# Kernel tuning notes

Measured on AMD Instinct MI355X. Metric: run time of the kernel, lower is better.

## Reference

```python
import jax
import jax.numpy as jnp
from jax import lax
import numpy as np

D_MODEL = 1024
BATCH = 2
SEQ = 8192
DEPTH = 4
DEC_BATCH = 8
DEC_SEQ = 16
PAST_LEN = 2048

CHUNK = 64
QBLOCK = 128
RMS_EPS = 1e-6
NEG_BIG = -1e30

RWKV_HEADS = 8
RWKV_HEAD_DIM = 64
RWKV_WIDTH = RWKV_HEADS * RWKV_HEAD_DIM
DECAY_LORA = 64
AAA_LORA = 64
RWKV_SHIFT_WIDTH = 3 * RWKV_WIDTH + DECAY_LORA + AAA_LORA
GN_EPS = 64e-5

MLA_HEADS = 8
MLA_NOPE = 64
MLA_ROPE = 32
MLA_V = 64
MLA_Q_LORA = 384
MLA_KV_LORA = 256
MLA_WIDTH = MLA_HEADS * MLA_V
ROPE_THETA = 10000.0

SB_HEADS = 8
SB_HEAD_DIM = 64
SB_WIDTH = SB_HEADS * SB_HEAD_DIM

N_BRANCH = 3
IN_SIZES = (RWKV_SHIFT_WIDTH, RWKV_WIDTH, MLA_Q_LORA, MLA_KV_LORA, MLA_ROPE, MLA_WIDTH,
            SB_WIDTH, SB_WIDTH, SB_WIDTH, SB_WIDTH, N_BRANCH * D_MODEL)
D_IN = (RWKV_SHIFT_WIDTH + RWKV_WIDTH + MLA_Q_LORA + MLA_KV_LORA + MLA_ROPE + MLA_WIDTH
        + 4 * SB_WIDTH + N_BRANCH * D_MODEL)
RWKV_SIZES = (RWKV_WIDTH, RWKV_WIDTH, RWKV_WIDTH, DECAY_LORA, AAA_LORA)


def _split(x, sizes):
    return jnp.split(x, np.cumsum(sizes)[:-1].tolist(), axis=-1)


def rms_norm(x, g, eps=RMS_EPS):
    xf = x.astype(jnp.float32)
    return xf * lax.rsqrt(jnp.mean(xf * xf, axis=-1, keepdims=True) + eps) * g.astype(jnp.float32)


def rope(x, pos):
    half = MLA_ROPE // 2
    inv = ROPE_THETA ** (-jnp.arange(half, dtype=jnp.float32) / half)
    ang = pos.astype(jnp.float32)[..., None] * inv
    cos, sin = jnp.cos(ang), jnp.sin(ang)
    x1, x2 = x[..., :half], x[..., half:]
    return jnp.concatenate([x1 * cos - x2 * sin, x1 * sin + x2 * cos], axis=-1)


def sweep_queries(fn, q, q_pos):
    T = q.shape[1]
    if T <= QBLOCK or T % QBLOCK:
        return fn(q, q_pos)
    nb = T // QBLOCK
    qb = jnp.moveaxis(q.reshape(q.shape[0], nb, QBLOCK, *q.shape[2:]), 1, 0)
    pb = q_pos.reshape(nb, QBLOCK)
    ob = lax.map(lambda args: fn(args[0], args[1]), (qb, pb))
    return jnp.moveaxis(ob, 0, 1).reshape(q.shape[0], T, *ob.shape[3:])


def chunk_softmax_attn(q, k, v, q_pos, k_pos):
    s = jnp.einsum('bqhd,bshd->bhqs', q, k).astype(jnp.float32) * (q.shape[-1] ** -0.5)
    mask = (k_pos // CHUNK)[None, :] <= (q_pos // CHUNK)[:, None]
    p = jax.nn.softmax(jnp.where(mask, s, NEG_BIG), axis=-1)
    return jnp.einsum('bhqs,bshd->bqhd', p, v.astype(jnp.float32))


def stick_breaking_attn(q, k, v, q_pos, k_pos):
    z = jnp.einsum('bqhd,bshd->bhqs', q, k).astype(jnp.float32) * (q.shape[-1] ** -0.5)
    mask = k_pos[None, :] < q_pos[:, None]
    log_1mb = jnp.where(mask, jax.nn.log_sigmoid(-z), 0.0)
    suffix = lax.cumsum(log_1mb, axis=3, reverse=True) - log_1mb
    a = jnp.where(mask, jnp.exp(jax.nn.log_sigmoid(z) + suffix), 0.0)
    return jnp.einsum('bhqs,bshd->bqhd', a, v.astype(jnp.float32))


def rwkv7_branch(p_shift, past_shift, S0, P, l):
    B, T, _ = p_shift.shape
    H, N = RWKV_HEADS, RWKV_HEAD_DIM
    prev = jnp.concatenate([past_shift.astype(p_shift.dtype), p_shift[:, :-1]], axis=1)
    xs = p_shift + (prev - p_shift) * P['rwkv_mu'][l]
    r, k, v, wd, ad = _split(xs, RWKV_SIZES)
    w_log = -jax.nn.softplus(-(P['rwkv_w0'][l] + jnp.tanh(wd) @ P['rwkv_w_up'][l])) - 0.5
    a = jax.nn.sigmoid(P['rwkv_a0'][l] + ad @ P['rwkv_a_up'][l])
    hd = lambda t: t.astype(jnp.float32).reshape(B, T, H, N)
    r, k, v, a = hd(r), hd(k), hd(v), hd(a)
    decay = jnp.exp(-jnp.exp(hd(w_log)))
    kk = k * P['rwkv_k_k'][l].reshape(H, N)
    kk = kk / jnp.maximum(jnp.sqrt(jnp.sum(kk * kk, axis=-1, keepdims=True)), 1e-12)
    k = k * (1.0 + (a - 1.0) * P['rwkv_k_a'][l].reshape(H, N))

    def step(S, inp):
        r_t, w_t, k_t, v_t, kk_t, a_t = inp
        sa = jnp.einsum('bhij,bhj->bhi', S, -kk_t)
        S = (S * w_t[:, :, None, :] + sa[..., :, None] * (kk_t * a_t)[..., None, :]
             + v_t[..., :, None] * k_t[..., None, :])
        return S, jnp.einsum('bhij,bhj->bhi', S, r_t)

    S_fin, ys = lax.scan(step, S0.astype(jnp.float32),
                         tuple(jnp.moveaxis(t, 1, 0) for t in (r, decay, k, v, kk, a)))
    y = jnp.moveaxis(ys, 0, 1)
    mu = jnp.mean(y, axis=-1, keepdims=True)
    var = jnp.mean(jnp.square(y - mu), axis=-1, keepdims=True)
    y = ((y - mu) * lax.rsqrt(var + GN_EPS)).reshape(B, T, RWKV_WIDTH) * P['rwkv_gn_g'][l] + P['rwkv_gn_b'][l]
    bonus = jnp.sum(r * k * P['rwkv_r_k'][l].reshape(H, N), axis=-1, keepdims=True) * v
    return y + bonus.reshape(B, T, RWKV_WIDTH), S_fin, p_shift[:, -1:]


def mla_branch(cq_raw, ckv_raw, kr_raw, past_ckv, past_kr, q_pos, k_pos, P, l):
    B, T, _ = cq_raw.shape
    q = (rms_norm(cq_raw, P['mla_q_norm'][l]) @ P['mla_w_uq'][l]).reshape(B, T, MLA_HEADS, MLA_NOPE + MLA_ROPE)
    q_nope = rms_norm(q[..., :MLA_NOPE], P['mla_qn_nope'][l])
    q_rope = rope(rms_norm(q[..., MLA_NOPE:], P['mla_qn_rope'][l]), q_pos[:, None])
    c_kv = rms_norm(ckv_raw, P['mla_kv_norm'][l])
    k_rope = rope(rms_norm(kr_raw, P['mla_kn_rope'][l]), q_pos)
    ckv_all = jnp.concatenate([past_ckv, c_kv], axis=1)
    kr_all = jnp.concatenate([past_kr, k_rope], axis=1)
    S = ckv_all.shape[1]
    kv = (ckv_all @ P['mla_w_ukv'][l]).reshape(B, S, MLA_HEADS, MLA_NOPE + MLA_V)
    k_nope = rms_norm(kv[..., :MLA_NOPE], P['mla_kn_nope'][l])
    v = kv[..., MLA_NOPE:]
    k = jnp.concatenate([k_nope, jnp.broadcast_to(kr_all[:, :, None, :].astype(jnp.float32),
                                                  (B, S, MLA_HEADS, MLA_ROPE))], axis=-1)
    qf = jnp.concatenate([q_nope, q_rope], axis=-1)
    o = sweep_queries(lambda qb, pb: chunk_softmax_attn(qb, k, v, pb, k_pos), qf, q_pos)
    return o.reshape(B, T, MLA_WIDTH), c_kv, k_rope


def sb_branch(q_raw, k_raw, v_raw, past_k, past_v, q_pos, k_pos):
    B, T, _ = q_raw.shape
    q = q_raw.reshape(B, T, SB_HEADS, SB_HEAD_DIM)
    k_new = k_raw.reshape(B, T, SB_HEADS, SB_HEAD_DIM)
    v_new = v_raw.reshape(B, T, SB_HEADS, SB_HEAD_DIM)
    k_all = jnp.concatenate([past_k, k_new], axis=1)
    v_all = jnp.concatenate([past_v, v_new], axis=1)
    o = sweep_queries(lambda qb, pb: stick_breaking_attn(qb, k_all, v_all, pb, k_pos), q, q_pos)
    return o.reshape(B, T, SB_WIDTH), k_new, v_new


def layer(x, c, q_pos, past, P, l):
    S0, shift0, ckv0, kr0, k0, v0 = past
    past_len = ckv0.shape[1]
    k_pos = jnp.concatenate([jnp.arange(past_len, dtype=jnp.int32), q_pos])
    mod = jax.nn.silu(c.astype(jnp.float32)) @ P['w_ada'][l] + P['b_ada'][l]
    shift, scale, gate = jnp.split(mod[:, None, :], 3, axis=-1)
    h = rms_norm(x, P['norm_g'][l]) * (1.0 + scale) + shift
    proj = h @ P['w_in'][l]
    pr, zA, cq, ckv, kr, zB, sq, sk, sv, zC, gates = _split(proj, IN_SIZES)
    yA, S1, shift1 = rwkv7_branch(pr, shift0, S0, P, l)
    yB, ckv1, kr1 = mla_branch(cq, ckv, kr, ckv0, kr0, q_pos, k_pos, P, l)
    yC, k1, v1 = sb_branch(sq, sk, sv, k0, v0, q_pos, k_pos)
    gA, gB, gC = jnp.split(jax.nn.sigmoid(gates), 3, axis=-1)
    merged = (gA * ((yA * jax.nn.silu(zA)) @ P['w_br_rwkv'][l])
              + gB * ((yB * jax.nn.silu(zB)) @ P['w_br_mla'][l])
              + gC * ((yC * jax.nn.silu(zC)) @ P['w_br_sb'][l]))
    x = x + gate * (merged @ P['w_out'][l])
    return x, (S1, shift1, ckv1, kr1, k1, v1)


def trunk(x, c, q_pos, pasts, P):
    new = []
    for l in range(DEPTH):
        x, st = layer(x, c, q_pos, pasts[l], P, l)
        new.append(st)
    stacked = [jnp.stack([st[i] for st in new], axis=0) for i in range(6)]
    return x, stacked


def setup_inputs(seed: int = 0) -> dict:
    key = jax.random.key(seed)
    ks = iter(jax.random.split(key, 48))
    f32 = jnp.float32

    def nrm(shape, scale=1.0):
        return jax.random.normal(next(ks), shape, f32) * scale

    def gain(shape):
        return 1.0 + nrm(shape, 0.05)

    D, L = D_MODEL, DEPTH
    return {
        'x_prompt': nrm((BATCH, SEQ, D)),
        'x_sample': nrm((DEC_BATCH, DEC_SEQ, D)),
        'state_rwkv_wkv': nrm((L, DEC_BATCH, RWKV_HEADS, RWKV_HEAD_DIM, RWKV_HEAD_DIM), 0.5),
        'state_rwkv_shift': nrm((L, DEC_BATCH, 1, RWKV_SHIFT_WIDTH)),
        'cache_mla_ckv': nrm((L, DEC_BATCH, PAST_LEN, MLA_KV_LORA)),
        'cache_mla_krope': nrm((L, DEC_BATCH, PAST_LEN, MLA_ROPE)),
        'cache_sb_k': nrm((L, DEC_BATCH, PAST_LEN, SB_HEADS, SB_HEAD_DIM)),
        'cache_sb_v': nrm((L, DEC_BATCH, PAST_LEN, SB_HEADS, SB_HEAD_DIM)),
        'c_prompt': nrm((BATCH, D)),
        'c_sample': nrm((DEC_BATCH, D)),
        'w_ada': nrm((L, D, 3 * D), 0.5 * D ** -0.5),
        'b_ada': nrm((L, 3 * D), 0.02),
        'norm_g': gain((L, D)),
        'w_in': nrm((L, D, D_IN), D ** -0.5),
        'rwkv_mu': jax.random.uniform(next(ks), (L, RWKV_SHIFT_WIDTH), f32),
        'rwkv_w0': nrm((L, RWKV_WIDTH), 0.5),
        'rwkv_w_up': nrm((L, DECAY_LORA, RWKV_WIDTH), 0.5 * DECAY_LORA ** -0.5),
        'rwkv_a0': nrm((L, RWKV_WIDTH), 0.5),
        'rwkv_a_up': nrm((L, AAA_LORA, RWKV_WIDTH), 0.5 * AAA_LORA ** -0.5),
        'rwkv_k_k': 0.85 + nrm((L, RWKV_WIDTH), 0.05),
        'rwkv_k_a': gain((L, RWKV_WIDTH)),
        'rwkv_r_k': nrm((L, RWKV_WIDTH), 0.1),
        'rwkv_gn_g': gain((L, RWKV_WIDTH)),
        'rwkv_gn_b': nrm((L, RWKV_WIDTH), 0.02),
        'w_br_rwkv': nrm((L, RWKV_WIDTH, D), RWKV_WIDTH ** -0.5),
        'mla_q_norm': gain((L, MLA_Q_LORA)),
        'mla_w_uq': nrm((L, MLA_Q_LORA, MLA_HEADS * (MLA_NOPE + MLA_ROPE)), MLA_Q_LORA ** -0.5),
        'mla_kv_norm': gain((L, MLA_KV_LORA)),
        'mla_w_ukv': nrm((L, MLA_KV_LORA, MLA_HEADS * (MLA_NOPE + MLA_V)), MLA_KV_LORA ** -0.5),
# ... rest of the reference not shown
```

## Files before the change

### kernel.hip

```cpp
#include <hip/hip_runtime.h>
#include <hip/hip_cooperative_groups.h>
#include <cstdio>
namespace cg = cooperative_groups;

#ifndef MULTI
#define MULTI 0
#endif

typedef unsigned short u16;
typedef __attribute__((ext_vector_type(8))) short bf16x8;
typedef __attribute__((ext_vector_type(16))) float f32x16;
typedef __attribute__((ext_vector_type(2))) __bf16 bf2_t;
typedef __attribute__((ext_vector_type(2))) float f2_t;
typedef __attribute__((ext_vector_type(4))) unsigned u32x4;
typedef __attribute__((ext_vector_type(2))) unsigned u32x2;
typedef __attribute__((ext_vector_type(4))) float f32x4v;
#define DI __device__ __forceinline__
#define MFMA32(a, b, c) __builtin_amdgcn_mfma_f32_32x32x16_bf16((a), (b), (c), 0, 0, 0)

constexpr int D = 1024, NL = 4, NP = 16384, NS = 128, NT = NP + NS, TP = 8192, TS = 16, PAST = 2048, SK = 2064;
constexpr int NKV = NP + 8 * SK;
constexpr int DIN = 8480;
constexpr float RMS_EPS = 1e-6f, GN_EPS = 64e-5f;
constexpr float LOG2E = 1.4426950408889634f;
// ... 554 lines not shown
      gemm_mainloop(acc, (const u16*)(p.ws + W_QN) + (size_t)m0 * 384, 384, (const u16*)(p.ws + W_WUQT) + ((size_t)l * 768 + nt * 128) * 384, 384, 384, smem);
      if (nt < 4) {
        const int head = nt * 2 + wn;
        float g0 = p.in[29][l * 64 + r] * QSCALE_MLA, g1 = p.in[29][l * 64 + 32 + r] * QSCALE_MLA;
#pragma unroll
        for (int bm = 0; bm < 2; bm++)
#pragma unroll
          for (int i = 0; i < 16; i++) {
            float a = acc[bm][0][i], b = acc[bm][1][i];
            float ss = red32(a * a + b * b); float rstd = rsqrtf(ss * (1.f / 64.f) + RMS_EPS);
            int row = m0 + wm * 64 + bm * 32 + crow(i, hl);
            u16* q = QF + (size_t)row * 768 + head * 96;
            q[r] = f2bf(a * rstd * g0); q[32 + r] = f2bf(b * rstd * g1);
          }
      } else {
        float g = p.in[30][l * 32 + r] * QSCALE_MLA;
#pragma unroll
        for (int bm = 0; bm < 2; bm++)
#pragma unroll
          for (int bn = 0; bn < 2; bn++)
#pragma unroll
            for (int i = 0; i < 16; i++) {
              const int head = (nt - 4) * 4 + wn * 2 + bn;
              float a = acc[bm][bn][i];
              float ss = red32(a * a); float rstd = rsqrtf(ss * (1.f / 32.f) + RMS_EPS);
              float xn = a * rstd * g; float pt = __shfl_xor(xn, 16);
              int row = m0 + wm * 64 + bm * 32 + crow(i, hl);
              const float* rp = rope + pos_of(row) * 32;
              float cs = rp[r & 15], sn = rp[16 + (r & 15)];
              float o = (r & 16) ? (pt * sn + xn * cs) : (xn * cs - pt * sn);
              QF[(size_t)row * 768 + head * 96 + 64 + r] = f2bf(o);
            }
      }
    } else {
      const int q = t - nQ, mt = q % 257, head = q / 257, m0 = mt * 128;
      gemm_mainloop(acc, (const u16*)(p.ws + W_CKVN) + (size_t)m0 * 256, 256, (const u16*)(p.ws + W_WUKVT) + ((size_t)l * 1024 + head * 128) * 256, 256, 256, smem);
      if (wn == 0) {
        float g0 = p.in[31][l * 64 + r], g1 = p.in[31][l * 64 + 32 + r];
#pragma unroll
        for (int bm = 0; bm < 2; bm++)
#pragma unroll
          for (int i = 0; i < 16; i++) {
            float a = acc[bm][0][i], b = acc[bm][1][i];
            float ss = red32(a * a + b * b); float rstd = rsqrtf(ss * (1.f / 64.f) + RMS_EPS);
            int krow = m0 + wm * 64 + bm * 32 + crow(i, hl);
            u16* k = KF + (size_t)krow * 768 + head * 96;
            k[r] = f2bf(a * rstd * g0); k[32 + r] = f2bf(b * rstd * g1);
          }
      } else {
#pragma unroll
        for (int bm = 0; bm < 2; bm++)
#pragma unroll
          for (int bn = 0; bn < 2; bn++)
#pragma unroll
            for (int g4 = 0; g4 < 4; g4++) {
              int krow = m0 + wm * 64 + bm * 32 + 8 * g4 + 4 * hl, d = bn * 32 + r;
              uint2 o; o.x = pk2(acc[bm][bn][4 * g4], acc[bm][bn][4 * g4 + 1]); o.y = pk2(acc[bm][bn][4 * g4 + 2], acc[bm][bn][4 * g4 + 3]);
              *(uint2*)(VT + vt_off(krow, head, d)) = o;
            }
      }
    }
  }
}

template <int DK, bool SB>
DI void attn_task(const u16* __restrict__ Qp, int qstride, int nq_valid, const u16* __restrict__ Kp, int kstride,
                  const u16* __restrict__ Vtp, int vstride, int nkeys, int qpos0,
                  const u16* __restrict__ Zp, u16* __restrict__ Yp, unsigned char* smem) {
  constexpr int KS = DK / 16, KSTR = DK + 8, KCH = DK / 8, NKL = 64 * KCH / 256;
  u16* sK = (u16*)smem; u16* sV = sK + 64 * KSTR;
  const int tid = TIDX(), lane = tid & 63, wave = tid >> 6, r = lane & 31, hl = lane >> 5;
  const int slot = wave * 32 + r;
  const bool wave_active = wave * 32 < nq_valid;
  const int qpos = qpos0 + slot;
  bf16x8 qf[KS];
  {
    const u16* qrow = Qp + (size_t)(slot < nq_valid ? slot : 0) * qstride + hl * 8;
#pragma unroll
    for (int ks = 0; ks < KS; ks++) qf[ks] = *(const bf16x8*)(qrow + ks * 16);
  }
  f32x16 O[2];
#pragma unroll
  for (int b = 0; b < 2; b++)
#pragma unroll
    for (int i = 0; i < 16; i++) O[b][i] = 0.f;
  float m_run = -1e30f, l_run = 0.f, R = 1.f;
  const int last_qpos = qpos0 + nq_valid - 1;
  int ntiles = SB ? (last_qpos - 1) / 64 + 1 : last_qpos / 64 + 1;
  { int mx = (nkeys + 63) >> 6; if (ntiles > mx) ntiles = mx; }
  const int wave_q0 = qpos0 + wave * 32;
  u32x4 rk[NKL], rv[2];
  auto prefetch = [&](int kt) {
#pragma unroll
    for (int i = 0; i < NKL; i++) { int c = tid + 256 * i; int row = c / KCH, ch = c - row * KCH; rk[i] = *(const u32x4*)(Kp + (size_t)(kt * 64 + row) * kstride + ch * 8); }
#pragma unroll
    for (int i = 0; i < 2; i++) { int c = tid + 256 * i; int row = c >> 3, ch = c & 7; rv[i] = *(const u32x4*)(Vtp + (size_t)row * vstride + kt * 64 + ch * 8); }
  };
  prefetch(SB ? ntiles - 1 : 0);
  for (int it = 0; it < ntiles; it++) {
    const int kt = SB ? ntiles - 1 - it : it;
    __syncthreads();
#pragma unroll
    for (int i = 0; i < NKL; i++) { int c = tid + 256 * i; int row = c / KCH, ch = c - row * KCH; *(u32x4*)(sK + row * KSTR + ch * 8) = rk[i]; }
#pragma unroll
    for (int i = 0; i < 2; i++) { int c = tid + 256 * i; int row = c >> 3, ch = c & 7; *(u32x4*)(sV + row * 72 + ch * 8) = rv[i]; }
    __syncthreads();
    { int nx = SB ? kt - 1 : kt + 1; if (it + 1 >= ntiles) nx = kt; prefetch(nx); }
    bool doit;
    if (SB) doit = wave_active && (kt * 64 < wave_q0 + 31);
    else doit = wave_active && (kt <= (wave_q0 >> 6));
    if (doit) {
    f32x16 S[2];
#pragma unroll
    for (int kb = 0; kb < 2; kb++) {
#pragma unroll
      for (int i = 0; i < 16; i++) S[kb][i] = 0.f;
#pragma unroll
      for (int ks = 0; ks < KS; ks++) {
        bf16x8 kf = *(const bf16x8*)(sK + (kb * 32 + r) * KSTR + ks * 16 + hl * 8);
        S[kb] = MFMA32(kf, qf[ks], S[kb]);
      }
    }
    const int key0 = kt * 64 + 4 * hl;
    if (!SB) {
      const bool need_mask = (kt + 1) * 64 > nkeys;
      if (need_mask) {
#pragma unroll
        for (int kb = 0; kb < 2; kb++)
#pragma unroll
          for (int i = 0; i < 16; i++) { int key = key0 + kb * 32 + (i & 3) + 8 * (i >> 2); if (key >= nkeys) S[kb][i] = -1e30f; }
      }
      float tmax = -1e30f;
#pragma unroll
      for (int kb = 0; kb < 2; kb++)
#pragma unroll
        for (int i = 0; i < 16; i++) tmax = fmaxf(tmax, S[kb][i]);
      tmax = fmaxf(tmax, __shfl_xor(tmax, 32));
      float m_new = fmaxf(m_run, tmax);
      float alpha = ex2(m_run - m_new);
      m_run = m_new;
      float ps = 0.f;
#pragma unroll
      for (int kb = 0; kb < 2; kb++)
#pragma unroll
        for (int i = 0; i < 16; i++) { float pv = ex2(S[kb][i] - m_new); S[kb][i] = pv; ps += pv; }
      l_run = l_run * alpha + ps;
#pragma unroll
      for (int b = 0; b < 2; b++)
#pragma unroll
        for (int i = 0; i < 16; i++) O[b][i] *= alpha;
    } else {
      const bool need_mask = (kt * 64 + 63 >= wave_q0) || ((kt + 1) * 64 > nkeys);
#pragma unroll
      for (int kb = 0; kb < 2; kb++)
#pragma unroll
        for (int i = 0; i < 16; i++) {
          float d = __builtin_amdgcn_rcpf(1.f + ex2(S[kb][i]));
          if (need_mask) { int key = key0 + kb * 32 + (i & 3) + 8 * (i >> 2); if (!(key < nkeys && key < qpos)) d = 1.f; }
          S[kb][i] = d;
        }
      float gs[8], pg[8], sa[8];
#pragma unroll
      for (int o = 0; o < 8; o++) { int kb = o >> 2, g = o & 3; gs[o] = (S[kb][4 * g] * S[kb][4 * g + 1]) * (S[kb][4 * g + 2] * S[kb][4 * g + 3]); }
#pragma unroll
      for (int o = 0; o < 8; o++) pg[o] = __shfl_xor(gs[o], 32);
      sa[7] = R;
#pragma unroll
      for (int o = 6; o >= 0; o--) sa[o] = sa[o + 1] * (gs[o + 1] * pg[o + 1]);
      const float total = sa[0] * (gs[0] * pg[0]);
#pragma unroll
      for (int o = 0; o < 8; o++) {
        int kb = o >> 2, g = o & 3;
        float c = hl == 0 ? sa[o] * pg[o] : sa[o];
#pragma unroll
        for (int e = 3; e >= 0; e--) {
          float d = S[kb][4 * g + e];
          S[kb][4 * g + e] = c - d * c;
          c *= d;
        }
      }
      R = total;
    }
#pragma unroll
    for (int kb = 0; kb < 2; kb++)
#pragma unroll
      for (int s2 = 0; s2 < 2; s2++) {
        uint4 u;
        u.x = pk2(S[kb][8 * s2], S[kb][8 * s2 + 1]); u.y = pk2(S[kb][8 * s2 + 2], S[kb][8 * s2 + 3]);
        u.z = pk2(S[kb][8 * s2 + 4], S[kb][8 * s2 + 5]); u.w = pk2(S[kb][8 * s2 + 6], S[kb][8 * s2 + 7]);
        bf16x8 pf = __builtin_bit_cast(bf16x8, u);
#pragma unroll
        for (int bd = 0; bd < 2; bd++) {
          const u16* vp = sV + (bd * 32 + r) * 72 + kb * 32 + s2 * 16 + hl * 4;
          uint2 lo = *(const uint2*)vp, hi = *(const uint2*)(vp + 8);
          uint4 vv; vv.x = lo.x; vv.y = lo.y; vv.z = hi.x; vv.w = hi.y;
          O[bd] = MFMA32(__builtin_bit_cast(bf16x8, vv), pf, O[bd]);
        }
      }
    }
    if (SB) {
      const bool lane_done = !wave_active || slot >= nq_valid || R < 1e-30f;
      const int wdone = __all(lane_done);
      if (__syncthreads_and(wdone)) break;
    }
  }
  if (wave_active && slot < nq_valid) {
    float sc = 1.f;
    if (!SB) { float lt = l_run + __shfl_xor(l_run, 32); sc = 1.f / lt; }
#pragma unroll
    for (int bd = 0; bd < 2; bd++)
#pragma unroll
      for (int g = 0; g < 4; g++) {
        int d0 = bd * 32 + 8 * g + 4 * hl;
        uint2 zz = *(const uint2*)(Zp + (size_t)slot * 512 + d0);
        uint2 o;
        o.x = pk2(O[bd][4 * g] * sc * bflo(zz.x), O[bd][4 * g + 1] * sc * bfhi(zz.x));
        o.y = pk2(O[bd][4 * g + 2] * sc * bflo(zz.y), O[bd][4 * g + 3] * sc * bfhi(zz.y));
        *(uint2*)(Yp + (size_t)slot * 512 + d0) = o;
      }
  }
}

template <int CTRL> DI float dpp_add(float x) {
  return x + __int_as_float(__builtin_amdgcn_update_dpp(0, __float_as_int(x), CTRL, 0xF, 0xF, true));
}
DI void allreduce16x2(float& a, float& b) {
  a = dpp_add<0xB1>(a); b = dpp_add<0xB1>(b); a = dpp_add<0x4E>(a); b = dpp_add<0x4E>(b);
  a = dpp_add<0x141>(a); b = dpp_add<0x141>(b); a = dpp_add<0x140>(a); b = dpp_add<0x140>(b);
}
#define SCAN_PREFETCH(slot, cc) { int c_ = (cc) < nch ? (cc) : nch - 1; size_t row = (size_t)(srow0 + c_ * 16 + lstep); \
    pw[slot] = *(const f32x4v*)(RWW + row * 512 + h * 64 + lpart); \
    _Pragma("unroll") for (int c = 0; c < 5; c++) px[slot][c] = *(const u32x2*)(RWX + row * 2560 + c * 512 + h * 64 + lpart); }
#define SCAN_STAGE(slot, bsel) { float* o = ops + ((bsel) * 16 + lstep) * 384 + lpart; \
    f32x4v r4 = {bflo(px[slot][0].x), bfhi(px[slot][0].x), bflo(px[slot][0].y), bfhi(px[slot][0].y)}; \
    f32x4v k4 = {bflo(px[slot][1].x), bfhi(px[slot][1].x), bflo(px[slot][1].y), bfhi(px[slot][1].y)}; \
    f32x4v v4 = {bflo(px[slot][2].x), bfhi(px[slot][2].x), bflo(px[slot][2].y), bfhi(px[slot][2].y)}; \
    f32x4v kk4 = {bflo(px[slot][3].x), bfhi(px[slot][3].x), bflo(px[slot][3].y), bfhi(px[slot][3].y)}; \
    f32x4v b4 = {bflo(px[slot][4].x), bfhi(px[slot][4].x), bflo(px[slot][4].y), bfhi(px[slot][4].y)}; \
    *(f32x4v*)(o) = pw[slot]; *(f32x4v*)(o + 64) = pw[slot] * r4; *(f32x4v*)(o + 128) = k4; *(f32x4v*)(o + 192) = v4; *(f32x4v*)(o + 256) = kk4; *(f32x4v*)(o + 320) = b4; \
    float br = b4.x * r4.x + b4.y * r4.y + b4.z * r4.z + b4.w * r4.w; \
    float kr = k4.x * r4.x + k4.y * r4.y + k4.z * r4.z + k4.w * r4.w; \
    allreduce16x2(br, kr); \
    if ((tid & 15) == 0) { sc[((bsel) * 16 + lstep) * 2] = br; sc[((bsel) * 16 + lstep) * 2 + 1] = kr; } }

DI void rwkv_pass1_task(const Params& p, int bh, int seg, int rq, unsigned char* smem) {
  float* ops = (float*)smem; float* sc = ops + 2 * 16 * 384;
  const int tid = TIDX(), i = tid >> 4, cg = tid & 15, cg4 = cg * 4;
  const int Rr = rq * 16 + i, h = bh & 7;
  const int srow0 = (bh >> 3) * TP + seg * 1024;
  const float* RWW = (const float*)(p.ws + W_RWW); const u16* RWX = (const u16*)(p.ws + W_RWX);
  float SL[4] = {0.f, 0.f, 0.f, 0.f}, SP[4];
#pragma unroll
  for (int e = 0; e < 4; e++) SP[e] = (cg4 + e == Rr) ? 1.f : 0.f;
  const int lstep = tid >> 4, lpart = (tid & 15) * 4;
  f32x4v pw[4]; u32x2 px[4][5];
  const int nch = 64;
  SCAN_PREFETCH(0, 0) SCAN_PREFETCH(1, 1) SCAN_PREFETCH(2, 2) SCAN_PREFETCH(3, 3)
  __syncthreads();
  SCAN_STAGE(0, 0)
  __syncthreads();
  __builtin_amdgcn_s_setprio(3);
  for (int cb = 0; cb < nch; cb += 4) {
#pragma unroll
    for (int k = 0; k < 4; k++) {
      const int c0 = cb + k;
      const int bsel = k & 1;
      SCAN_PREFETCH(k, c0 + 4)
#pragma unroll
      for (int st = 0; st < 16; st++) {
        const float* o = ops + (bsel * 16 + st) * 384;
        f32x4v w = *(const f32x4v*)(o + cg4), kp = *(const f32x4v*)(o + 128 + cg4);
        f32x4v kkv = *(const f32x4v*)(o + 256 + cg4), bb = *(const f32x4v*)(o + 320 + cg4);
        float v = o[192 + Rr];
        float d1 = SL[0] * kkv.x + SL[1] * kkv.y + SL[2] * kkv.z + SL[3] * kkv.w;
        float d2 = SP[0] * kkv.x + SP[1] * kkv.y + SP[2] * kkv.z + SP[3] * kkv.w;
        allreduce16x2(d1, d2);
        const float saL = -d1, saP = -d2;
        SL[0] = SL[0] * w.x + (saL * bb.x + v * kp.x); SP[0] = SP[0] * w.x + saP * bb.x;
        SL[1] = SL[1] * w.y + (saL * bb.y + v * kp.y); SP[1] = SP[1] * w.y + saP * bb.y;
        SL[2] = SL[2] * w.z + (saL * bb.z + v * kp.z); SP[2] = SP[2] * w.z + saP * bb.z;
        SL[3] = SL[3] * w.w + (saL * bb.w + v * kp.w); SP[3] = SP[3] * w.w + saP * bb.w;
      }
      SCAN_STAGE(((k + 1) & 3), (bsel ^ 1))
      __syncthreads();
    }
  }
  __builtin_amdgcn_s_setprio(0);
  const size_t so = ((size_t)(bh * 7 + seg)) * 4096 + Rr * 64 + cg4;
  *(float4*)((float*)(p.ws + W_SLOC) + so) = make_float4(SL[0], SL[1], SL[2], SL[3]);
  *(float4*)((float*)(p.ws + W_PMAT) + so) = make_float4(SP[0], SP[1], SP[2], SP[3]);
}

DI void allreduce16x4(float& a, float& b, float& c, float& d) {
  a = dpp_add<0xB1>(a); b = dpp_add<0xB1>(b); c = dpp_add<0xB1>(c); d = dpp_add<0xB1>(d);
  a = dpp_add<0x4E>(a); b = dpp_add<0x4E>(b); c = dpp_add<0x4E>(c); d = dpp_add<0x4E>(d);
  a = dpp_add<0x141>(a); b = dpp_add<0x141>(b); c = dpp_add<0x141>(c); d = dpp_add<0x141>(d);
  a = dpp_add<0x140>(a); b = dpp_add<0x140>(b); c = dpp_add<0x140>(c); d = dpp_add<0x140>(d);
}
DI void rwkv_scan_task(const Params& p, int srow0, int T, int h, int rq, const float* S0, float* Sout, int comb_bh, int comb_seg, unsigned char* smem) {
  if (rq & 1) return;
  float* ops = (float*)smem;
  float* sc = ops + 2 * 16 * 384;
  float* ybuf = sc + 64;
  const int tid = TIDX(), i = tid >> 4, cg = tid & 15, cg4 = cg * 4;
  const float* RWW = (const float*)(p.ws + W_RWW); const u16* RWX = (const u16*)(p.ws + W_RWX); float* YRAW = (float*)(p.ws + W_YRAW);
  float S[2][4];
#pragma unroll
  for (int g = 0; g < 2; g++) {
    const int Rr = (rq + g) * 16 + i;
    if (S0) { float4 s = *(const float4*)(S0 + Rr * 64 + cg4); S[g][0] = s.x; S[g][1] = s.y; S[g][2] = s.z; S[g][3] = s.w; }
    else { S[g][0] = S[g][1] = S[g][2] = S[g][3] = 0.f; }
  }
  if (comb_bh >= 0 && comb_seg > 0) {
    const float* SLOC = (const float*)(p.ws + W_SLOC) + (size_t)comb_bh * 7 * 4096;
    const float* PMAT = (const float*)(p.ws + W_PMAT) + (size_t)comb_bh * 7 * 4096;
    float* srow = ops;
#pragma unroll
    for (int g = 0; g < 2; g++) { float4 s = *(const float4*)(SLOC + ((rq + g) * 16 + i) * 64 + cg4); S[g][0] = s.x; S[g][1] = s.y; S[g][2] = s.z; S[g][3] = s.w; }
    for (int sp = 1; sp < comb_seg; sp++) {
      __syncthreads();
#pragma unroll
      for (int g = 0; g < 2; g++) *(float4*)(srow + (g * 16 + i) * 64 + cg4) = make_float4(S[g][0], S[g][1], S[g][2], S[g][3]);
      __syncthreads();
      float4 a0 = *(const float4*)(SLOC + (size_t)sp * 4096 + (rq * 16 + i) * 64 + cg4);
      float4 a1 = *(const float4*)(SLOC + (size_t)sp * 4096 + (rq * 16 + 16 + i) * 64 + cg4);
      const float* P = PMAT + (size_t)sp * 4096 + cg4;
#pragma unroll 8
      for (int k = 0; k < 64; k++) {
        float s0 = srow[i * 64 + k], s1 = srow[(16 + i) * 64 + k]; float4 pv = *(const float4*)(P + k * 64);
        a0.x += s0 * pv.x; a0.y += s0 * pv.y; a0.z += s0 * pv.z; a0.w += s0 * pv.w;
        a1.x += s1 * pv.x; a1.y += s1 * pv.y; a1.z += s1 * pv.z; a1.w += s1 * pv.w;
      }
      S[0][0] = a0.x; S[0][1] = a0.y; S[0][2] = a0.z; S[0][3] = a0.w;
      S[1][0] = a1.x; S[1][1] = a1.y; S[1][2] = a1.z; S[1][3] = a1.w;
    }
  }
  const int lstep = tid >> 4, lpart = (tid & 15) * 4;
  f32x4v pw[2]; u32x2 px[2][5];
  const int nch = T >> 4;
  SCAN_PREFETCH(0, 0) SCAN_PREFETCH(1, 1)
  __syncthreads();
  SCAN_STAGE(0, 0)
  __syncthreads();
  __builtin_amdgcn_s_setprio(3);
  for (int cb = 0; cb < nch; cb += 4) {
#pragma unroll
    for (int k = 0; k < 4; k++) {
      const int c0 = cb + k;
      if (c0 < nch) {
        const int bsel = k & 1;
        SCAN_PREFETCH((k & 1), c0 + 2)
        float yk0 = 0.f, yk1 = 0.f;
#pragma unroll 8
        for (int st = 0; st < 16; st++) {
          const float* o = ops + (bsel * 16 + st) * 384;
          f32x4v w = *(const f32x4v*)(o + cg4), wr = *(const f32x4v*)(o + 64 + cg4), kp = *(const f32x4v*)(o + 128 + cg4);
          f32x4v kkv = *(const f32x4v*)(o + 256 + cg4), bb = *(const f32x4v*)(o + 320 + cg4);
          float v0 = o[192 + rq * 16 + i], v1 = o[192 + rq * 16 + 16 + i];
          float br = sc[(bsel * 16 + st) * 2], kr = sc[(bsel * 16 + st) * 2 + 1];
          float da0 = S[0][0] * kkv.x + S[0][1] * kkv.y + S[0][2] * kkv.z + S[0][3] * kkv.w;
          float dy0 = S[0][0] * wr.x + S[0][1] * wr.y + S[0][2] * wr.z + S[0][3] * wr.w;
          float da1 = S[1][0] * kkv.x + S[1][1] * kkv.y + S[1][2] * kkv.z + S[1][3] * kkv.w;
          float dy1 = S[1][0] * wr.x + S[1][1] * wr.y + S[1][2] * wr.z + S[1][3] * wr.w;
          allreduce16x4(da0, dy0, da1, dy1);
          S[0][0] = S[0][0] * w.x + (v0 * kp.x - da0 * bb.x); S[1][0] = S[1][0] * w.x + (v1 * kp.x - da1 * bb.x);
          S[0][1] = S[0][1] * w.y + (v0 * kp.y - da0 * bb.y); S[1][1] = S[1][1] * w.y + (v1 * kp.y - da1 * bb.y);
          S[0][2] = S[0][2] * w.z + (v0 * kp.z - da0 * bb.z); S[1][2] = S[1][2] * w.z + (v1 * kp.z - da1 * bb.z);
          S[0][3] = S[0][3] * w.w + (v0 * kp.w - da0 * bb.w); S[1][3] = S[1][3] * w.w + (v1 * kp.w - da1 * bb.w);
          float y0 = dy0 - da0 * br + v0 * kr, y1 = dy1 - da1 * br + v1 * kr;
          yk0 = (cg == st) ? y0 : yk0; yk1 = (cg == st) ? y1 : yk1;
        }
        ybuf[bsel * 512 + cg * 16 + i] = yk0; ybuf[bsel * 512 + 256 + cg * 16 + i] = yk1;
        SCAN_STAGE(((k + 1) & 1), (bsel ^ 1))
        __syncthreads();
        {
          float* yo = YRAW + (size_t)(srow0 + c0 * 16 + (tid >> 4)) * 512 + h * 64 + rq * 16 + (tid & 15);
          yo[0] = ybuf[bsel * 512 + tid]; yo[16] = ybuf[bsel * 512 + 256 + tid];
        }
      }
    }
  }
  __builtin_amdgcn_s_setprio(0);
  if (Sout) {
#pragma unroll
    for (int g = 0; g < 2; g++) *(float4*)(Sout + ((rq + g) * 16 + i) * 64 + cg4) = make_float4(S[g][0], S[g][1], S[g][2], S[g][3]);
  }
}
constexpr int PH5_TASKS = 512 + 128 + 2048 + 256;
DI void phase5_task(const Params& p, int l, int task, unsigned char* smem) {
  const u16* Z = (const u16*)(p.ws + W_Z); u16* YG = (u16*)(p.ws + W_YG);
  if (task < 512) {
    int bh = task >> 5, seg = 7 - ((task >> 2) & 7), rq = task & 3, b = bh >> 3, h = bh & 7;
    rwkv_scan_task(p, b * TP + seg * 1024, 1024, h, rq, nullptr, seg == 7 ? p.out + O_WKV_P + ((size_t)((l * 2 + b) * 8 + h)) * 4096 : nullptr, bh, seg, smem);
    return;
  }
  task -= 448;
  if (task < 2240) {
    int which, b, h, row0, nq, qpos0, kbase, nkeys; size_t vto; int vstr;
    if (task < 192) { int j = task - 64; which = j >> 6; int bh = j & 63; b = bh >> 3; h = bh & 7; row0 = NP + b * 16; nq = 16; qpos0 = PAST; kbase = NP + b * SK; nkeys = SK; vto = VT_S_OFF + (size_t)((b * 8 + h) * 64) * SK; vstr = SK; }
    else { int j = task - 192; int qb = 63 - (j >> 5); which = (j >> 4) & 1; int bh = j & 15; b = bh >> 3; h = bh & 7; row0 = b * TP + qb * 128; nq = 128; qpos0 = qb * 128; kbase = b * TP; nkeys = TP; vto = (size_t)((b * 8 + h) * 64) * 8192; vstr = 8192; }
    if (which == 0)
      attn_task<64, true>((const u16*)(p.ws + W_SQ) + (size_t)row0 * 512 + h * 64, 512, nq, (const u16*)(p.ws + W_SBK) + (size_t)kbase * 512 + h * 64, 512,
                          (const u16*)(p.ws + W_SBVT) + vto, vstr, nkeys, qpos0, Z + ((size_t)2 * NT + row0) * 512 + h * 64, YG + ((size_t)2 * NT + row0) * 512 + h * 64, smem);
    else
      attn_task<96, false>((const u16*)(p.ws + W_QF) + (size_t)row0 * 768 + h * 96, 768, nq, (const u16*)(p.ws + W_KF) + (size_t)kbase * 768 + h * 96, 768,
                           (const u16*)(p.ws + W_MLAVT) + vto, vstr, nkeys, qpos0, Z + ((size_t)1 * NT + row0) * 512 + h * 64, YG + ((size_t)1 * NT + row0) * 512 + h * 64, smem);
    return;
  }
  {
    int j = task - 2240; int bh = j >> 2, rq = j & 3, b = bh >> 3, h = bh & 7;
    size_t so = ((size_t)((l * 8 + b) * 8 + h)) * 4096;
    rwkv_scan_task(p, NP + b * 16, 16, h, rq, p.in[2] + so, p.out + O_WKV_S + so, -1, 0, smem);
  }
}
DI void phase5(const Params& p, int l, unsigned char* smem) {
  __shared__ int s_task;
  int* ctr = (int*)(p.ws + W_CTR) + l;
  while (true) {
    __syncthreads();
    if (TIDX() == 0) s_task = atomicAdd(ctr, 1);
    __syncthreads();
    int q = s_task;
    if (q >= PH5_TASKS) break;
    int task = q < 1024 ? ((q & 1) ? 512 + (q >> 1) : (q >> 1)) : q;
    phase5_task(p, l, task, smem);
  }
}
DI void phase5b(const Params& p, int l) {
  const int lane = TIDX() & 63, wave = TIDX() >> 6;
  const float* YRAW = (const float*)(p.ws + W_YRAW); const u16* RWX = (const u16*)(p.ws + W_RWX); const float* RHO = (const float*)(p.ws + W_RHO);
  const u16* Z = (const u16*)(p.ws + W_Z); u16* YG = (u16*)(p.ws + W_YG);
  for (int task = blockIdx.x; task < NT / 4; task += gridDim.x) {
    const int row = task * 4 + wave, c0 = lane * 8;
    float y[8];
    { float4 a = *(const float4*)(YRAW + (size_t)row * 512 + c0), b = *(const float4*)(YRAW + (size_t)row * 512 + c0 + 4);
      y[0] = a.x; y[1] = a.y; y[2] = a.z; y[3] = a.w; y[4] = b.x; y[5] = b.y; y[6] = b.z; y[7] = b.w; }
    float s = 0.f;
#pragma unroll
    for (int j = 0; j < 8; j++) s += y[j];
    s += __shfl_xor(s, 1); s += __shfl_xor(s, 2); s += __shfl_xor(s, 4);
    float mu = s * (1.f / 64.f), vs = 0.f;
#pragma unroll
    for (int j = 0; j < 8; j++) { float d = y[j] - mu; vs += d * d; }
    vs += __shfl_xor(vs, 1); vs += __shfl_xor(vs, 2); vs += __shfl_xor(vs, 4);
    float rstd = rsqrtf(vs * (1.f / 64.f) + GN_EPS);
    float rho = RHO[(size_t)row * 8 + (lane >> 3)];
    uint4 vv = *(const uint4*)(RWX + (size_t)row * 2560 + 1024 + c0);
    uint4 zz = *(const uint4*)(Z + (size_t)row * 512 + c0);
    float vf[8] = {bflo(vv.x), bfhi(vv.x), bflo(vv.y), bfhi(vv.y), bflo(vv.z), bfhi(vv.z), bflo(vv.w), bfhi(vv.w)};
    float zf[8] = {bflo(zz.x), bfhi(zz.x), bflo(zz.y), bfhi(zz.y), bflo(zz.z), bfhi(zz.z), bflo(zz.w), bfhi(zz.w)};
    float o[8];
#pragma unroll
    for (int j = 0; j < 8; j++) o[j] = ((y[j] - mu) * rstd * p.in[22][l * 512 + c0 + j] + p.in[23][l * 512 + c0 + j] + rho * vf[j]) * zf[j];
    uint4 ob; ob.x = pk2(o[0], o[1]); ob.y = pk2(o[2], o[3]); ob.z = pk2(o[4], o[5]); ob.w = pk2(o[6], o[7]);
    *(uint4*)(YG + (size_t)row * 512 + c0) = ob;
  }
}

DI void wave_gemm32(f32x16& acc, const u16* A, int lda, const u16* Bt, int ldb, int K) {
  const int lane = TIDX() & 63, r = lane & 31, hl = lane >> 5;
  const u16* ap = A + (size_t)r * lda + hl * 8; const u16* bp = Bt + (size_t)r * ldb + hl * 8;
#pragma unroll 8
  for (int k = 0; k < K; k += 16) { bf16x8 a = *(const bf16x8*)(ap + k); bf16x8 b = *(const bf16x8*)(bp + k); acc = MFMA32(a, b, acc); }
}
DI void phase6(const Params& p, int l, unsigned char* smem) {
  const u16* H = (const u16*)(p.ws + W_H); const u16* WinT = (const u16*)(p.ws + W_WINT);
  const u16* YG = (const u16*)(p.ws + W_YG); u16* MG = (u16*)(p.ws + W_MG);
  for (int t0 = blockIdx.x; t0 < 32 + 128 * 8; t0 += gridDim.x) {
    if (t0 < 32) {
      const int lane = TIDX() & 63, wave = TIDX() >> 6, r = lane & 31, hl = lane >> 5;
      const int unit = t0 * 4 + wave, row0 = NP + (unit & 3) * 32, n0 = (unit >> 2) * 32;
      f32x16 mm;
#pragma unroll
      for (int i = 0; i < 16; i++) mm[i] = 0.f;
#pragma unroll 1
      for (int g = 0; g < 3; g++) {
        f32x16 ay, ag;
#pragma unroll
        for (int i = 0; i < 16; i++) { ay[i] = 0.f; ag[i] = 0.f; }
        wave_gemm32(ay, YG + ((size_t)g * NT + row0) * 512, 512, (const u16*)(p.ws + W_WBRT) + ((size_t)(l * 3 + g) * 1024 + n0) * 512, 512, 512);
        wave_gemm32(ag, H + (size_t)row0 * 1024, 1024, WinT + (size_t)(5408 + g * 1024 + n0) * 1024, 1024, 1024);
#pragma unroll
        for (int i = 0; i < 16; i++) mm[i] += sigmoidf_(ag[i]) * ay[i];
      }
#pragma unroll
      for (int i = 0; i < 16; i++) MG[(size_t)(row0 + crow(i, hl)) * 1024 + n0 + r] = f2bf(mm[i]);
      continue;
    }
    const int t = t0 - 32;
    const int bq = t & 511, mt = (bq & 7) * 16 + ((bq >> 3) & 15), nt = (t >> 9) * 4 + (bq >> 7), m0 = mt * 128, n0 = nt * 128;

    unsigned mpk[2][2][8];
#pragma unroll
    for (int a = 0; a < 2; a++)
#pragma unroll
      for (int b = 0; b < 2; b++)
#pragma unroll
        for (int j = 0; j < 8; j++) mpk[a][b][j] = 0u;
#pragma unroll 1
    for (int g = 0; g < 3; g++) {
      f32x16 acc[2][2]; zero_acc(acc);
      gemm_mainloop(acc, YG + ((size_t)g * NT + m0) * 512, 512, (const u16*)(p.ws + W_WBRT) + ((size_t)(l * 3 + g) * 1024 + n0) * 512, 512, 512, smem);
      unsigned ypk[2][2][8];
#pragma unroll
      for (int a = 0; a < 2; a++)
#pragma unroll
        for (int b = 0; b < 2; b++)
#pragma unroll
          for (int j = 0; j < 8; j++) ypk[a][b][j] = pk2(acc[a][b][2 * j], acc[a][b][2 * j + 1]);
      zero_acc(acc);
      gemm_mainloop(acc, H + (size_t)m0 * 1024, 1024, WinT + (size_t)(5408 + g * 1024 + n0) * 1024, 1024, 1024, smem);
#pragma unroll
      for (int a = 0; a < 2; a++)
#pragma unroll
        for (int b = 0; b < 2; b++)
#pragma unroll
          for (int j = 0; j < 8; j++) {
            float lo = bflo(mpk[a][b][j]) + sigmoidf_(acc[a][b][2 * j]) * bflo(ypk[a][b][j]);
            float hi = bfhi(mpk[a][b][j]) + sigmoidf_(acc[a][b][2 * j + 1]) * bfhi(ypk[a][b][j]);
            mpk[a][b][j] = pk2(lo, hi);
          }
    }
    {
      const int lane = TIDX() & 63, wave = TIDX() >> 6, wm = wave >> 1, wn = wave & 1, r = lane & 31, hl = lane >> 5;
#pragma unroll
      for (int a = 0; a < 2; a++)
#pragma unroll
        for (int b = 0; b < 2; b++)
#pragma unroll
          for (int j = 0; j < 8; j++) {
            int col = n0 + wn * 64 + b * 32 + r;
            int row0 = m0 + wm * 64 + a * 32;
            MG[(size_t)(row0 + crow(2 * j, hl)) * 1024 + col] = (u16)(mpk[a][b][j] & 0xffffu);
            MG[(size_t)(row0 + crow(2 * j + 1, hl)) * 1024 + col] = (u16)(mpk[a][b][j] >> 16);
          }
    }
  }
}
DI void phase7(const Params& p, int l, unsigned char* smem) {
  const u16* MG = (const u16*)(p.ws + W_MG);
  const float* mod = (const float*)(p.ws + W_MOD);
  const int ntile = 32 + 128 * 8, nextra = (l + 1 < NL) ? WIN_TT + SMALLW_TT : 0;
  for (int t0 = blockIdx.x; t0 < ntile + nextra; t0 += gridDim.x) {
    if (t0 >= ntile + WIN_TT) { smallw_transpose_task(p, l + 1, t0 - ntile - WIN_TT, smem); continue; }
    if (t0 >= ntile) { win_transpose_task(p, l + 1, t0 - ntile, smem); continue; }
    if (t0 < 32) {
      const int lane = TIDX() & 63, wave = TIDX() >> 6, r = lane & 31, hl = lane >> 5;
      const int unit = t0 * 4 + wave, row0 = NP + (unit & 3) * 32, n0 = (unit >> 2) * 32;
      f32x16 a;
#pragma unroll
      for (int i = 0; i < 16; i++) a[i] = 0.f;
      wave_gemm32(a, MG + (size_t)row0 * 1024, 1024, (const u16*)(p.ws + W_WOUTT) + ((size_t)l * 1024 + n0) * 1024, 1024, 1024);
#pragma unroll
      for (int i = 0; i < 16; i++) {
        const int row = row0 + crow(i, hl), col = n0 + r;
        float xo = xrow_ptr(p, l, row)[col];
        float gt = mod[(l * 10 + bidx_of(row)) * 3072 + 2048 + col];
        p.out[(size_t)row * D + col] = xo + gt * a[i];
      }
      continue;
    }
    const int t = t0 - 32;
    const int bq = t & 511, mt = (bq & 7) * 16 + ((bq >> 3) & 15), nt = (t >> 9) * 4 + (bq >> 7), m0 = mt * 128, n0 = nt * 128;

    f32x16 acc[2][2]; zero_acc(acc);
    gemm_mainloop(acc, MG + (size_t)m0 * 1024, 1024, (const u16*)(p.ws + W_WOUTT) + ((size_t)l * 1024 + n0) * 1024, 1024, 1024, smem);
    foreach_acc(acc, m0, n0, [&](int row, int col, float v) {
      float xo = xrow_ptr(p, l, row)[col];
      float gt = mod[(l * 10 + bidx_of(row)) * 3072 + 2048 + col];
      p.out[(size_t)row * D + col] = xo + gt * v;
    });
  }
}

#define XB_TMO      128
#define XB_XCNT(j)  (256  + 64 * (j))
#define XB_XSUB(j)  (1280 + 64 * (j))
#define XB_XGEN(j)  (2304 + 64 * (j))
#define XB_TOP      3328
#define XB_TOPGEN   3392
#define XB_SPIN_CAP (1u << 18)
DI unsigned xb_ld(unsigned* q) { return __hip_atomic_load(q, __ATOMIC_RELAXED, __HIP_MEMORY_SCOPE_AGENT); }
DI unsigned xb_add(unsigned* q, unsigned v) { return __hip_atomic_fetch_add(q, v, __ATOMIC_RELAXED, __HIP_MEMORY_SCOPE_AGENT); }
DI unsigned xb_xcc_id() { return (unsigned)__builtin_amdgcn_s_getreg((3 << 11) | 20) & 0xFu; }
#define XB_SPIN(cond, bar) do { unsigned _sp = 0; while (cond) { __builtin_amdgcn_s_sleep(1); \
    if ((++_sp & 255u) == 0u) { if (xb_ld(&(bar)[XB_TMO])) break; if (_sp > XB_SPIN_CAP) { atomicAdd(&(bar)[XB_TMO], 1u); break; } } } } while (0)
DI void xbar(const Params& p, unsigned* xbst) {
  asm volatile("s_waitcnt vmcnt(0)" ::: "memory");
  __syncthreads();
  if (TIDX() == 0) {
    unsigned* bar = (unsigned*)(p.ws + W_XBAR);
    const unsigned x = xb_xcc_id();
    __builtin_amdgcn_s_waitcnt(0);
    const unsigned nloc = xbst[0], nx = xbst[1];
    const unsigned old = xb_add(&bar[XB_XSUB(x)], 1u);
    const unsigned gen = old / nloc;
    if (old + 1u == (gen + 1u) * nloc) {
      __builtin_amdgcn_fence(__ATOMIC_RELEASE, "agent");
      asm volatile("s_waitcnt vmcnt(0)" ::: "memory");
      const unsigned og = xb_add(&bar[XB_TOP], 1u);
      const unsigned tg = og / nx;
      if (og + 1u == (tg + 1u) * nx) xb_add(&bar[XB_TOPGEN], 1u);
      else XB_SPIN(xb_ld(&bar[XB_TOPGEN]) == tg, bar);
      __builtin_amdgcn_fence(__ATOMIC_ACQUIRE, "agent");
      xb_add(&bar[XB_XGEN(x)], 1u);
      asm volatile("s_waitcnt vmcnt(0)" ::: "memory");
    } else {
      XB_SPIN(xb_ld(&bar[XB_XGEN(x)]) == gen, bar);
      __builtin_amdgcn_fence(__ATOMIC_ACQUIRE, "agent");
      asm volatile("s_waitcnt vmcnt(0)" ::: "memory");
    }
  }
  __syncthreads();
}
DI int opq(int v) { asm volatile("" : "+s"(v)); return v; }
#if MULTI
template <int PH> __global__ void __launch_bounds__(256, 2) phase_kernel(Params p, int l) {
  __shared__ __attribute__((aligned(16))) unsigned char smem[SMEM_BYTES];
  if (PH == 0) phase0(p, smem);
  if (PH == 1) phase1(p, l);
  if (PH == 2) phase2(p, l, smem);
  if (PH == 3) phase3(p, l);
  if (PH == 4) phase4(p, l, smem);
  if (PH == 5) phase5(p, l, smem);
  if (PH == 6) phase5b(p, l);
  if (PH == 7) phase6(p, l, smem);
  if (PH == 8) phase7(p, l, smem);
}
#else
__global__ void __launch_bounds__(256, 2) mega_kernel(Params p_arg) {
  __shared__ __attribute__((aligned(16))) unsigned char smem[SMEM_BYTES];
  const Params& p = *(const Params*)__builtin_amdgcn_kernarg_segment_ptr();
  cg::grid_group grid = cg::this_grid();
  __shared__ unsigned xbst[4];
  if (TIDX() == 0) (void)xb_add((unsigned*)(p.ws + W_XBAR) + XB_XCNT(xb_xcc_id()), 1u);
  phase0(p, smem);
  grid.sync();
  if (TIDX() == 0) {
    unsigned* bar = (unsigned*)(p.ws + W_XBAR);
    const unsigned x = xb_xcc_id();
    unsigned cnt = 0u, mine = 0u;
    for (unsigned j = 0; j < 16; ++j) { const unsigned c = xb_ld(&bar[XB_XCNT(j)]); cnt += (c > 0u) ? 1u : 0u; mine = (j == x) ? c : mine; }
    xbst[0] = mine > 0u ? mine : 1u; xbst[1] = cnt > 0u ? cnt : 1u;
  }
  for (int l = 0; l < NL; l++) {
    phase1(p, opq(l)); xbar(p, xbst);
    phase2(p, opq(l), smem); xbar(p, xbst);
    phase3(p, opq(l)); xbar(p, xbst);
    phase4(p, opq(l), smem); xbar(p, xbst);
    phase5(p, opq(l), smem); xbar(p, xbst);
    phase5b(p, opq(l)); xbar(p, xbst);
    phase6(p, opq(l), smem); xbar(p, xbst);
    phase7(p, opq(l), smem); xbar(p, xbst);
  }
}
#endif

extern "C" void kernel_launch(void* const* d_in, const int* in_sizes, int n_in, void* d_out, int out_size, void* d_ws, size_t ws_size, hipStream_t stream) {
  Params p{};
  for (int i = 0; i < 36; i++) p.in[i] = (const float*)d_in[i];
  p.out = (float*)d_out;
  p.ws = (unsigned char*)d_ws;
  if (ws_size < W_TOTAL) fprintf(stderr, "workspace too small: %zu < %zu\n", ws_size, (size_t)W_TOTAL);
  hipMemsetAsync((unsigned char*)d_ws + W_CTR, 0, 256 + 3456 * 4, stream);
#if MULTI
  const int G = 1024;
  phase_kernel<0><<<G, 256, 0, stream>>>(p, 0);
  for (int l = 0; l < NL; l++) {
    phase_kernel<1><<<G, 256, 0, stream>>>(p, l);
    phase_kernel<2><<<G, 256, 0, stream>>>(p, l);
    phase_kernel<3><<<G, 256, 0, stream>>>(p, l);
    phase_kernel<4><<<G, 256, 0, stream>>>(p, l);
    phase_kernel<5><<<G, 256, 0, stream>>>(p, l);
    phase_kernel<6><<<G, 256, 0, stream>>>(p, l);
    phase_kernel<7><<<G, 256, 0, stream>>>(p, l);
    phase_kernel<8><<<G, 256, 0, stream>>>(p, l);
  }
#else
  static int grid_blocks = 0;
  if (!grid_blocks) {
    int dev = 0, cus = 0, per_cu = 0;
    hipGetDevice(&dev);
    hipDeviceGetAttribute(&cus, hipDeviceAttributeMultiprocessorCount, dev);
    hipOccupancyMaxActiveBlocksPerMultiprocessor(&per_cu, mega_kernel, 256, 0);
    if (per_cu > 2) per_cu = 2;
    grid_blocks = cus * per_cu;
  }
  void* args[] = {&p};
  hipError_t e = hipLaunchCooperativeKernel((void*)mega_kernel, dim3(grid_blocks), dim3(256), args, 0, stream);
// ... 4 lines not shown
```

Measured before the change: 7.691 ms.

## Remap RWKV scan threads to one state row with 8-column slices

```diff
diff --git a/kernel.hip b/kernel.hip
--- a/kernel.hip
+++ b/kernel.hip
@@ -880,37 +880,29 @@
   float* ops = (float*)smem;
   float* sc = ops + 2 * 16 * 384;
   float* ybuf = sc + 64;
-  const int tid = TIDX(), i = tid >> 4, cg = tid & 15, cg4 = cg * 4;
+  const int tid = TIDX(), i = tid >> 3, c8 = tid & 7, c0 = c8 * 8;
+  const int Rr = rq * 16 + i;
   const float* RWW = (const float*)(p.ws + W_RWW); const u16* RWX = (const u16*)(p.ws + W_RWX); float* YRAW = (float*)(p.ws + W_YRAW);
-  float S[2][4];
-#pragma unroll
-  for (int g = 0; g < 2; g++) {
-    const int Rr = (rq + g) * 16 + i;
-    if (S0) { float4 s = *(const float4*)(S0 + Rr * 64 + cg4); S[g][0] = s.x; S[g][1] = s.y; S[g][2] = s.z; S[g][3] = s.w; }
-    else { S[g][0] = S[g][1] = S[g][2] = S[g][3] = 0.f; }
-  }
+  f32x4v S[2];
+  if (S0) { S[0] = *(const f32x4v*)(S0 + Rr * 64 + c0); S[1] = *(const f32x4v*)(S0 + Rr * 64 + c0 + 4); }
+  else { S[0] = (f32x4v){0.f, 0.f, 0.f, 0.f}; S[1] = S[0]; }
   if (comb_bh >= 0 && comb_seg > 0) {
     const float* SLOC = (const float*)(p.ws + W_SLOC) + (size_t)comb_bh * 7 * 4096;
     const float* PMAT = (const float*)(p.ws + W_PMAT) + (size_t)comb_bh * 7 * 4096;
     float* srow = ops;
-#pragma unroll
-    for (int g = 0; g < 2; g++) { float4 s = *(const float4*)(SLOC + ((rq + g) * 16 + i) * 64 + cg4); S[g][0] = s.x; S[g][1] = s.y; S[g][2] = s.z; S[g][3] = s.w; }
+    S[0] = *(const f32x4v*)(SLOC + Rr * 64 + c0); S[1] = *(const f32x4v*)(SLOC + Rr * 64 + c0 + 4);
     for (int sp = 1; sp < comb_seg; sp++) {
       __syncthreads();
-#pragma unroll
-      for (int g = 0; g < 2; g++) *(float4*)(srow + (g * 16 + i) * 64 + cg4) = make_float4(S[g][0], S[g][1], S[g][2], S[g][3]);
+      *(f32x4v*)(srow + i * 64 + c0) = S[0]; *(f32x4v*)(srow + i * 64 + c0 + 4) = S[1];
       __syncthreads();
-      float4 a0 = *(const float4*)(SLOC + (size_t)sp * 4096 + (rq * 16 + i) * 64 + cg4);
-      float4 a1 = *(const float4*)(SLOC + (size_t)sp * 4096 + (rq * 16 + 16 + i) * 64 + cg4);
-      const float* P = PMAT + (size_t)sp * 4096 + cg4;
+      f32x4v a0 = *(const f32x4v*)(SLOC + (size_t)sp * 4096 + Rr * 64 + c0), a1 = *(const f32x4v*)(SLOC + (size_t)sp * 4096 + Rr * 64 + c0 + 4);
+      const float* P = PMAT + (size_t)sp * 4096 + c0;
 #pragma unroll 8
       for (int k = 0; k < 64; k++) {
-        float s0 = srow[i * 64 + k], s1 = srow[(16 + i) * 64 + k]; float4 pv = *(const float4*)(P + k * 64);
-        a0.x += s0 * pv.x; a0.y += s0 * pv.y; a0.z += s0 * pv.z; a0.w += s0 * pv.w;
-        a1.x += s1 * pv.x; a1.y += s1 * pv.y; a1.z += s1 * pv.z; a1.w += s1 * pv.w;
-      }
-      S[0][0] = a0.x; S[0][1] = a0.y; S[0][2] = a0.z; S[0][3] = a0.w;
-      S[1][0] = a1.x; S[1][1] = a1.y; S[1][2] = a1.z; S[1][3] = a1.w;
+        const float sv = srow[i * 64 + k];
+        a0 += sv * *(const f32x4v*)(P + k * 64); a1 += sv * *(const f32x4v*)(P + k * 64 + 4);
+      }
+      S[0] = a0; S[1] = a1;
     }
   }
   const int lstep = tid >> 4, lpart = (tid & 15) * 4;
@@ -924,45 +916,44 @@
   for (int cb = 0; cb < nch; cb += 4) {
 #pragma unroll
     for (int k = 0; k < 4; k++) {
-      const int c0 = cb + k;
-      if (c0 < nch) {
+      const int cc = cb + k;
+      if (cc < nch) {
         const int bsel = k & 1;
-        SCAN_PREFETCH((k & 1), c0 + 2)
-        float yk0 = 0.f, yk1 = 0.f;
-#pragma unroll 8
-        for (int st = 0; st < 16; st++) {
-          const float* o = ops + (bsel * 16 + st) * 384;
-          f32x4v w = *(const f32x4v*)(o + cg4), wr = *(const f32x4v*)(o + 64 + cg4), kp = *(const f32x4v*)(o + 128 + cg4);
-          f32x4v kkv = *(const f32x4v*)(o + 256 + cg4), bb = *(const f32x4v*)(o + 320 + cg4);
-          float v0 = o[192 + rq * 16 + i], v1 = o[192 + rq * 16 + 16 + i];
-          float br = sc[(bsel * 16 + st) * 2], kr = sc[(bsel * 16 + st) * 2 + 1];
-          float da0 = S[0][0] * kkv.x + S[0][1] * kkv.y + S[0][2] * kkv.z + S[0][3] * kkv.w;
-          float dy0 = S[0][0] * wr.x + S[0][1] * wr.y + S[0][2] * wr.z + S[0][3] * wr.w;
-          float da1 = S[1][0] * kkv.x + S[1][1] * kkv.y + S[1][2] * kkv.z + S[1][3] * kkv.w;
-          float dy1 = S[1][0] * wr.x + S[1][1] * wr.y + S[1][2] * wr.z + S[1][3] * wr.w;
-          allreduce16x4(da0, dy0, da1, dy1);
-          S[0][0] = S[0][0] * w.x + (v0 * kp.x - da0 * bb.x); S[1][0] = S[1][0] * w.x + (v1 * kp.x - da1 * bb.x);
-          S[0][1] = S[0][1] * w.y + (v0 * kp.y - da0 * bb.y); S[1][1] = S[1][1] * w.y + (v1 * kp.y - da1 * bb.y);
-          S[0][2] = S[0][2] * w.z + (v0 * kp.z - da0 * bb.z); S[1][2] = S[1][2] * w.z + (v1 * kp.z - da1 * bb.z);
-          S[0][3] = S[0][3] * w.w + (v0 * kp.w - da0 * bb.w); S[1][3] = S[1][3] * w.w + (v1 * kp.w - da1 * bb.w);
-          float y0 = dy0 - da0 * br + v0 * kr, y1 = dy1 - da1 * br + v1 * kr;
-          yk0 = (cg == st) ? y0 : yk0; yk1 = (cg == st) ? y1 : yk1;
+        SCAN_PREFETCH((k & 1), cc + 2)
+#pragma unroll
+        for (int j = 0; j < 2; j++) {
+          float yk = 0.f;
+#pragma unroll
+          for (int u = 0; u < 8; u++) {
+            const float* o = ops + (bsel * 16 + j * 8 + u) * 384;
+            const float v = o[192 + Rr];
+            const float br = sc[(bsel * 16 + j * 8 + u) * 2], kr = sc[(bsel * 16 + j * 8 + u) * 2 + 1];
+            f32x4v d1v = S[0] * *(const f32x4v*)(o + 256 + c0) + S[1] * *(const f32x4v*)(o + 256 + c0 + 4);
+            f32x4v d2v = S[0] * *(const f32x4v*)(o + 64 + c0) + S[1] * *(const f32x4v*)(o + 64 + c0 + 4);
+            float d1 = (d1v.x + d1v.y) + (d1v.z + d1v.w), d2 = (d2v.x + d2v.y) + (d2v.z + d2v.w);
+            d1 = dpp_add<0xB1>(d1); d2 = dpp_add<0xB1>(d2); d1 = dpp_add<0x4E>(d1); d2 = dpp_add<0x4E>(d2);
+            d1 = dpp_add<0x141>(d1); d2 = dpp_add<0x141>(d2);
+#pragma unroll
+            for (int m = 0; m < 2; m++) {
+              const f32x4v w = *(const f32x4v*)(o + c0 + 4 * m), kp = *(const f32x4v*)(o + 128 + c0 + 4 * m), bb = *(const f32x4v*)(o + 320 + c0 + 4 * m);
+              S[m] = S[m] * w + (kp * v - bb * d1);
+            }
+            const float y = d2 - d1 * br + v * kr;
+            yk = (u == c8) ? y : yk;
+          }
+          ybuf[bsel * 512 + (j * 8 + c8) * 32 + i] = yk;
         }
-        ybuf[bsel * 512 + cg * 16 + i] = yk0; ybuf[bsel * 512 + 256 + cg * 16 + i] = yk1;
         SCAN_STAGE(((k + 1) & 1), (bsel ^ 1))
         __syncthreads();
-        {
-          float* yo = YRAW + (size_t)(srow0 + c0 * 16 + (tid >> 4)) * 512 + h * 64 + rq * 16 + (tid & 15);
-          yo[0] = ybuf[bsel * 512 + tid]; yo[16] = ybuf[bsel * 512 + 256 + tid];
+        if (tid < 128) {
+          const int st = tid >> 3, i4 = (tid & 7) * 4;
+          *(f32x4v*)(YRAW + (size_t)(srow0 + cc * 16 + st) * 512 + h * 64 + rq * 16 + i4) = *(const f32x4v*)(ybuf + bsel * 512 + st * 32 + i4);
         }
       }
     }
   }
   __builtin_amdgcn_s_setprio(0);
-  if (Sout) {
-#pragma unroll
-    for (int g = 0; g < 2; g++) *(float4*)(Sout + ((rq + g) * 16 + i) * 64 + cg4) = make_float4(S[g][0], S[g][1], S[g][2], S[g][3]);
-  }
+  if (Sout) { *(f32x4v*)(Sout + Rr * 64 + c0) = S[0]; *(f32x4v*)(Sout + Rr * 64 + c0 + 4) = S[1]; }
 }
 constexpr int PH5_TASKS = 512 + 128 + 2048 + 256;
 DI void phase5_task(const Params& p, int l, int task, unsigned char* smem) {
```

Result: no change. 7.645 ms (-0.6%).
